# Optimization experiments

Hardware: AMD Instinct MI355X
Metric: run time of the kernel (lower is better)

## Reference

```python
"""Hybrid streaming-encoder residual block (parallel head groups, Hymba-style).

One trunk layer:
  h  = x + W_out [ DiffAttn(group A heads) ; ConformerConv(group B channels) ]( RMSNorm(x) )
  y  = h + SwiGLU( RMSNorm(h) )
A single combined input projection produces the q/k/v columns of the
differential-attention head group and the GLU pointwise columns of the
Conformer-convolution channel group; both group outputs are concatenated and
passed through a single output projection (which also serves as the final
pointwise projection of the convolution module).

Inputs:  x (BATCH, SEQ, D_MODEL) float32, per-layer weights stacked on a leading DEPTH axis.
Output:  (BATCH, SEQ, D_MODEL)
"""
import math
import jax, jax.numpy as jnp
from jax import lax
import numpy as np

D_MODEL = 2048
BATCH = 4
SEQ = 8192
DEPTH = 1

CHUNK = 64
Q_BLOCK = 128
ATT_HEADS = 4
ATT_HEAD_DIM = 128
ATT_V_DIM = 2 * ATT_HEAD_DIM
ATT_WIDTH = ATT_HEADS * ATT_V_DIM
ROPE_THETA = 10000.0
CONV_CH = D_MODEL - ATT_WIDTH
CONV_WIDTH = 31
QK_COLS = ATT_HEADS * 2 * ATT_HEAD_DIM
IN_COLS = 2 * QK_COLS + ATT_WIDTH + 2 * CONV_CH
MIX_WIDTH = ATT_WIDTH + CONV_CH
FFN_HIDDEN = int(math.ceil(8 * D_MODEL / 3 / 256) * 256)
EPS = 1e-6
LN_EPS = 1e-5


def rms_norm(x, g, eps=EPS):
    xf = x.astype(jnp.float32)
    y = xf * lax.rsqrt(jnp.mean(xf * xf, axis=-1, keepdims=True) + eps)
    return (y * g.astype(jnp.float32)).astype(x.dtype)


def layer_norm(x, g, b, eps=LN_EPS):
    xf = x.astype(jnp.float32)
    mu = jnp.mean(xf, axis=-1, keepdims=True)
    var = jnp.mean(jnp.square(xf - mu), axis=-1, keepdims=True)
    y = (xf - mu) * lax.rsqrt(var + eps)
    return (y * g.astype(jnp.float32) + b.astype(jnp.float32)).astype(x.dtype)


def rope_tables(seq, dim):
    inv_freq = ROPE_THETA ** (-jnp.arange(0, dim, 2, dtype=jnp.float32) / dim)
    ang = jnp.arange(seq, dtype=jnp.float32)[:, None] * inv_freq[None, :]
    ang = jnp.concatenate([ang, ang], axis=-1)
    return jnp.cos(ang), jnp.sin(ang)


def apply_rope(t, cos, sin):
    half = t.shape[-1] // 2
    t1, t2 = t[..., :half], t[..., half:]
    rot = jnp.concatenate([-t2, t1], axis=-1)
    c = cos[None, :, None, None, :].astype(t.dtype)
    s = sin[None, :, None, None, :].astype(t.dtype)
    return t * c + rot * s


def diff_attention(q, k, v, lam):
    """q,k: (B,S,H,2,d) ; v: (B,S,H,E) ; lam: scalar. Block-causal chunk mask."""
    B, S, H, _, d = q.shape
    E = v.shape[-1]
    nb = S // Q_BLOCK
    scale = 1.0 / math.sqrt(d)
    qb = q.reshape(B, nb, Q_BLOCK, H, 2, d).transpose(1, 0, 2, 3, 4, 5)
    key_chunk = jnp.arange(S) // CHUNK

    def one_block(args):
        q_blk, i = args
        q_chunk = (i * Q_BLOCK + jnp.arange(Q_BLOCK)) // CHUNK
        s = jnp.einsum('bqhcd,bkhcd->bhcqk', q_blk, k).astype(jnp.float32) * scale
        mask = key_chunk[None, :] <= q_chunk[:, None]
        s = jnp.where(mask[None, None, None], s, -jnp.inf)
        p = jax.nn.softmax(s, axis=-1)
        w = p[:, :, 0] - lam * p[:, :, 1]
        return jnp.einsum('bhqk,bkhe->bqhe', w.astype(v.dtype), v)

    out = lax.map(one_block, (qb, jnp.arange(nb)))
    return out.transpose(1, 0, 2, 3, 4).reshape(B, S, H, E)


def causal_depthwise_conv(u, w, b):
    y = lax.conv_general_dilated(
        u, w.astype(u.dtype), window_strides=(1,), padding=[(CONV_WIDTH - 1, 0)],
        dimension_numbers=('NWC', 'WIO', 'NWC'), feature_group_count=u.shape[-1])
    return y + b.astype(u.dtype)


def setup_inputs(seed: int = 0) -> dict:
    key = jax.random.key(seed)
    ks = jax.random.split(key, 20)
    f32 = jnp.float32
    L = DEPTH
    d = ATT_HEAD_DIM
    nrm = lambda k, shape, s: jax.random.normal(k, shape, f32) * s
    return {
        "x": jax.random.normal(ks[0], (BATCH, SEQ, D_MODEL), f32),
        "norm1_g": 1.0 + nrm(ks[1], (L, D_MODEL), 0.02),
        "w_in": nrm(ks[2], (L, D_MODEL, IN_COLS), D_MODEL ** -0.5),
        "q_norm_g": 1.0 + nrm(ks[3], (L, d), 0.02),
        "k_norm_g": 1.0 + nrm(ks[4], (L, d), 0.02),
        "lambda_q1": nrm(ks[5], (L, d), 0.1),
        "lambda_k1": nrm(ks[6], (L, d), 0.1),
        "lambda_q2": nrm(ks[7], (L, d), 0.1),
        "lambda_k2": nrm(ks[8], (L, d), 0.1),
        "subln_g": 1.0 + nrm(ks[9], (L, ATT_V_DIM), 0.02),
        "conv_w": nrm(ks[10], (L, CONV_WIDTH, 1, CONV_CH), CONV_WIDTH ** -0.5),
        "conv_b": nrm(ks[11], (L, CONV_CH), 0.02),
        "conv_ln_g": 1.0 + nrm(ks[12], (L, CONV_CH), 0.02),
        "conv_ln_b": nrm(ks[13], (L, CONV_CH), 0.02),
        "w_out": nrm(ks[14], (L, MIX_WIDTH, D_MODEL), MIX_WIDTH ** -0.5),
        "norm2_g": 1.0 + nrm(ks[15], (L, D_MODEL), 0.02),
        "w_gate": nrm(ks[16], (L, D_MODEL, FFN_HIDDEN), D_MODEL ** -0.5),
        "w_up": nrm(ks[17], (L, D_MODEL, FFN_HIDDEN), D_MODEL ** -0.5),
        "w_down": nrm(ks[18], (L, FFN_HIDDEN, D_MODEL), FFN_HIDDEN ** -0.5),
    }


def reference(x, norm1_g, w_in, q_norm_g, k_norm_g, lambda_q1, lambda_k1,
              lambda_q2, lambda_k2, subln_g, conv_w, conv_b, conv_ln_g,
              conv_ln_b, w_out, norm2_g, w_gate, w_up, w_down):
    B, S, D = x.shape
    H, d = ATT_HEADS, ATT_HEAD_DIM
    cos, sin = rope_tables(S, d)
    h = x
    for l in range(DEPTH):
        lambda_init = 0.8 - 0.6 * math.exp(-0.3 * l)
        xn = rms_norm(h, norm1_g[l])
        proj = jnp.einsum('bsd,dn->bsn', xn, w_in[l].astype(xn.dtype))
        q, k, v, ga, gg = jnp.split(
            proj, np.cumsum([QK_COLS, QK_COLS, ATT_WIDTH, CONV_CH]).tolist(), axis=-1)
        q = q.reshape(B, S, H, 2, d)
        k = k.reshape(B, S, H, 2, d)
        v = v.reshape(B, S, H, ATT_V_DIM)
        q = apply_rope(rms_norm(q, q_norm_g[l]), cos, sin)
        k = apply_rope(rms_norm(k, k_norm_g[l]), cos, sin)
        lam = (jnp.exp(jnp.sum(lambda_q1[l].astype(jnp.float32) * lambda_k1[l].astype(jnp.float32)))
               - jnp.exp(jnp.sum(lambda_q2[l].astype(jnp.float32) * lambda_k2[l].astype(jnp.float32)))
               + lambda_init)
        att = diff_attention(q, k, v, lam)
        att = rms_norm(att, subln_g[l]) * (1.0 - lambda_init)
        att = att.reshape(B, S, ATT_WIDTH)
        u = ga * jax.nn.sigmoid(gg)
        u = causal_depthwise_conv(u, conv_w[l], conv_b[l])
        u = jax.nn.silu(layer_norm(u, conv_ln_g[l], conv_ln_b[l]))
        mixed = jnp.concatenate([att, u], axis=-1)
        h = h + jnp.einsum('bsm,md->bsd', mixed, w_out[l].astype(mixed.dtype))
        hn = rms_norm(h, norm2_g[l])
        a = jnp.einsum('bsd,df->bsf', hn, w_gate[l].astype(hn.dtype))
        bu = jnp.einsum('bsd,df->bsf', hn, w_up[l].astype(hn.dtype))
        h = h + jnp.einsum('bsf,fd->bsd', jax.nn.silu(a) * bu, w_down[l].astype(hn.dtype))
    return h
```

## Files before the change

### kernel.hip

```cpp
#include <hip/hip_runtime.h>
#include <hip/hip_cooperative_groups.h>
#include <cstdio>
#include <cstdint>
namespace pg8 {
#define PG8_LAS __attribute__((address_space(3)))
typedef unsigned short bf16_t;
typedef short bf16x8 __attribute__((ext_vector_type(8)));
typedef float f32x4 __attribute__((ext_vector_type(4)));
typedef unsigned u32x4 __attribute__((ext_vector_type(4)));
constexpr int BM = 256, BK = 64, HALF = 128, HTB = HALF * BK * 2  , STAGE_BYTES = 8 * HTB, NXCD = 8, WGM = 8;

__host__ __device__ __forceinline__ int lds_byte(int r, int c) { const int st = (r >> 4) * 2 + (c >> 5), rr = r & 15, cc = c & 31, ob = rr * 64 + cc * 2; return st * 1024 + (ob ^ (((ob >> 9) & 1) << 5)); }
__host__ __device__ __forceinline__ void stage_rc(int b, int& R, int& C) { const int st = b / 1024, sb = b % 1024, swz = sb ^ (((sb >> 9) & 1) << 5); R = (st >> 1) * 16 + swz / 64; C = (st & 1) * 32 + (swz % 64) / 2; }
__host__ __device__ __forceinline__ int perm32(int rho) { const int n = rho >> 4, i = rho & 15; return 8 * (i >> 2) + 4 * n + (i & 3); }

struct Unit { int pm, pn; };
struct Gemm { const bf16_t* A; const bf16_t* Bt; int M, N, K; };

struct StaticOrder {
    int nM, nN, nwg, G, c, rep;
    __host__ __device__ void init(int M, int N, int G_, int c_) { nM = M / BM; nN = N / BM; nwg = nM * nN; G = G_; c = c_; rep = 1; }
    __host__ __device__ bool next(int i, Unit& u) const {
        if (rep > 1) { const int cnt = (nwg - c + G - 1) / G; if (i >= cnt * rep) return false; i = i % cnt; }
        const long L = (long)i * G + c; if (L >= nwg) return false;
// ... 115 lines not shown
#pragma unroll
                for (int bj = 0; bj < 2; ++bj)
#pragma unroll
                    for (int n = 0; n < 2; ++n) { const f32x4 h = *(const f32x4*)(base + off + bj * HALF + n * 16) + acc[ai][bj][m][n];
                        *(f32x4*)(out + off + bj * HALF + n * 16) = h; ss += (h[0] * h[0] + h[1] * h[1]) + (h[2] * h[2] + h[3] * h[3]);
                        unsigned long long w = (unsigned long long)cvt_pk_bf16(h[0], h[1]) | ((unsigned long long)cvt_pk_bf16(h[2], h[3]) << 32);
                        *(unsigned long long*)(hb + off + bj * HALF + n * 16) = w; }
                ss += __shfl_xor(ss, 16); ss += __shfl_xor(ss, 32);
                if (fq == 0) red[(ai * HALF + wr * 64 + m * 16 + fr) * 4 + wc] = ss; }
        asm volatile("s_waitcnt lgkmcnt(0)" ::: "memory"); __builtin_amdgcn_s_barrier(); asm volatile("" ::: "memory");
        { const int t = threadIdx.x; if (t < 256) { const f32x4 p = *(const PG8_LAS f32x4*)(red + t * 4); rss[(size_t)(u.pm * BM + t) * 8 + u.pn] = (p[0] + p[1]) + (p[2] + p[3]); } }
        asm volatile("s_waitcnt lgkmcnt(0)" ::: "memory"); __builtin_amdgcn_s_barrier(); asm volatile("" ::: "memory");
    }
};
struct OrderRs : StaticOrder {
    const float* rsv; int wr_, lane_;
    mutable float a0, a1, b0, b1; mutable int n_ready;
    __device__ __forceinline__ void a_ready(const Unit& u) const {
        const float* p = rsv + u.pm * BM + wr_ * 64 + lane_;
        if (n_ready & 1) { b0 = p[0]; b1 = p[HALF]; } else { a0 = p[0]; a1 = p[HALF]; }
        ++n_ready;
    }
};
struct EpiSwiGLUP {
    static constexpr bool PERM = true, AFTER_DRAIN = false;
    bf16_t* O; int ldc; const OrderRs* S; mutable int n_done;
    __device__ __forceinline__ void operator()(const f32x4 (&acc)[2][2][4][2], const Unit& u, int wr, int wc, int fr, int fq) const {
        const int row0 = u.pm * BM + wr * 64 + fr; bf16_t* base = O + u.pn * 128 + wc * 32 + 8 * fq;
        const bool par = (n_done & 1) != 0; ++n_done;
        const float r0 = par ? S->b0 : S->a0, r1 = par ? S->b1 : S->a1;
#pragma unroll
        for (int ai = 0; ai < 2; ++ai)
#pragma unroll
            for (int m = 0; m < 4; ++m) { const int row = row0 + ai * HALF + m * 16; bf16_t* rowp = base + (size_t)row * ldc;
                const float rs = __builtin_bit_cast(float, __builtin_amdgcn_ds_bpermute((m * 16 + fr) << 2, __builtin_bit_cast(int, ai ? r1 : r0)));
                f32x4 v[2];
#pragma unroll
                for (int n = 0; n < 2; ++n) { const f32x4 a = acc[ai][0][m][n] * rs, b = acc[ai][1][m][n] * rs;
                    v[n] = (f32x4){a[0] * sigmoid_fast(a[0]) * b[0], a[1] * sigmoid_fast(a[1]) * b[1], a[2] * sigmoid_fast(a[2]) * b[2], a[3] * sigmoid_fast(a[3]) * b[3]}; }
                *(u32x4*)rowp = pack8(v[0], v[1]); }
    }
};
struct EpiResNorm2 {
    static constexpr bool PERM = true, AFTER_DRAIN = false;
    const float* base; float* out; bf16_t* hb; float* rss; int ldc; PG8_LAS float* red;
    __device__ __forceinline__ void operator()(const f32x4 (&acc)[2][2][4][2], const Unit& u, int wr, int wc, int fr, int fq) const {
        const int row0 = u.pm * BM + wr * 64 + fr, col0 = u.pn * BM + wc * 32 + 8 * fq;
#pragma unroll
        for (int ai = 0; ai < 2; ++ai)
#pragma unroll
            for (int m = 0; m < 4; ++m) { const int row = row0 + ai * HALF + m * 16; const size_t off = (size_t)row * ldc + col0; float ss = 0.f;
#pragma unroll
                for (int bj = 0; bj < 2; ++bj) { const f32x4 h0 = *(const f32x4*)(base + off + bj * HALF) + acc[ai][bj][m][0], h1 = *(const f32x4*)(base + off + bj * HALF + 4) + acc[ai][bj][m][1];
                    ss += ((h0[0] * h0[0] + h0[1] * h0[1]) + (h0[2] * h0[2] + h0[3] * h0[3])) + ((h1[0] * h1[0] + h1[1] * h1[1]) + (h1[2] * h1[2] + h1[3] * h1[3]));
                    *(u32x4*)(hb + off + bj * HALF) = pack8(h0, h1); }
                ss += __shfl_xor(ss, 16); ss += __shfl_xor(ss, 32);
                if (fq == 0) red[(ai * HALF + wr * 64 + m * 16 + fr) * 4 + wc] = ss; }
        asm volatile("s_waitcnt lgkmcnt(0)" ::: "memory"); __builtin_amdgcn_s_barrier(); asm volatile("" ::: "memory");
        { const int t = threadIdx.x; if (t < 256) { const f32x4 p = *(const PG8_LAS f32x4*)(red + t * 4); rss[(size_t)(u.pm * BM + t) * 8 + u.pn] = (p[0] + p[1]) + (p[2] + p[3]); } }
        asm volatile("s_waitcnt lgkmcnt(0)" ::: "memory"); __builtin_amdgcn_s_barrier(); asm volatile("" ::: "memory");
    }
};
struct EpiResB {
    static constexpr bool PERM = true, AFTER_DRAIN = false;
    const bf16_t* hb; float* out; int ldc;
    __device__ __forceinline__ void operator()(const f32x4 (&acc)[2][2][4][2], const Unit& u, int wr, int wc, int fr, int fq) const {
        const int row0 = u.pm * BM + wr * 64 + fr, col0 = u.pn * BM + wc * 32 + 8 * fq;
#pragma unroll
        for (int ai = 0; ai < 2; ++ai)
#pragma unroll
            for (int m = 0; m < 4; ++m) { const size_t off = (size_t)(row0 + ai * HALF + m * 16) * ldc + col0;
#pragma unroll
                for (int bj = 0; bj < 2; ++bj) { const u32x4 w = *(const u32x4*)(hb + off + bj * HALF);
                    const f32x4 h0 = {__builtin_bit_cast(float, w.x << 16), __builtin_bit_cast(float, w.x & 0xffff0000u), __builtin_bit_cast(float, w.y << 16), __builtin_bit_cast(float, w.y & 0xffff0000u)};
                    const f32x4 h1 = {__builtin_bit_cast(float, w.z << 16), __builtin_bit_cast(float, w.z & 0xffff0000u), __builtin_bit_cast(float, w.w << 16), __builtin_bit_cast(float, w.w & 0xffff0000u)};
                    *(f32x4*)(out + off + bj * HALF) = h0 + acc[ai][bj][m][0]; *(f32x4*)(out + off + bj * HALF + 4) = h1 + acc[ai][bj][m][1]; } }
    }
};
struct EpiRes {
    static constexpr bool PERM = false, AFTER_DRAIN = false;
    const float* base; float* out; int ldc;
    __device__ __forceinline__ void operator()(const f32x4 (&acc)[2][2][4][2], const Unit& u, int wr, int wc, int fr, int fq) const {
        const int row0 = u.pm * BM + wr * 64 + fr, col0 = u.pn * BM + wc * 32 + 4 * fq;
#pragma unroll
        for (int ai = 0; ai < 2; ++ai)
#pragma unroll
            for (int m = 0; m < 4; ++m) { const size_t off = (size_t)(row0 + ai * HALF + m * 16) * ldc + col0;
#pragma unroll
                for (int bj = 0; bj < 2; ++bj)
#pragma unroll
                    for (int n = 0; n < 2; ++n) { const f32x4 b = *(const f32x4*)(base + off + bj * HALF + n * 16); *(f32x4*)(out + off + bj * HALF + n * 16) = b + acc[ai][bj][m][n]; } }
    }
};
template <class Epi, class Sched, bool ALIGN_EPI = false, bool SP2 = false>
__device__ __forceinline__ void gemm_phase(PG8_LAS unsigned char* lds, const Gemm g, const Sched& S, const Epi& E) {
    const int tid = threadIdx.x, wid = __builtin_amdgcn_readfirstlane(tid >> 6), lane = tid & 63, wr = wid >> 2, wc = wid & 3, fr = lane & 15, fq = lane >> 4;
    const int K = g.K, nt = K / BK;
    unsigned voffA[2], voffB[2];
#pragma unroll
    for (int i = 0; i < 2; ++i) { int R, C; stage_rc(tid * 16 + i * 8192, R, C); const int Rb = Epi::PERM ? ((R & ~31) + perm32(R & 31)) : R;
        voffA[i] = (unsigned)(R * K + C) * 2u; voffB[i] = (unsigned)(Rb * K + C) * 2u; }
    const size_t kstep = (size_t)(BK * 2);
    const size_t hstep = (size_t)HALF * K * 2;
    const size_t tstep = 2 * hstep;
    const unsigned ldsw = (unsigned)wid * 1024u;
    const int aoff = lds_byte(wr * 64 + fr, fq * 8), boff = lds_byte(wc * 32 + fr, fq * 8);
// ... 60 lines not shown
            PG8_LDB(B1, 0, 1); PG8_STAGE(PG8_SB(0, 0), b2, voffB);
            PG8_BAR; PG8_WAIT_L(0); PG8_MMA(0, 1, At, B1); PG8_BAR;
            PG8_LDA(At, 0, 1); PG8_STAGE(PG8_SA(0, 0), a2, voffA);
            PG8_BAR; PG8_WAIT_L(0); PG8_MMA(1, 0, At, B0); PG8_BAR; PG8_SCHED;
            PG8_STAGE(PG8_SB(0, 1), b2 + hstep, voffB);
            PG8_WAIT_V(6); PG8_BAR; PG8_MMA(1, 1, At, B1); PG8_BAR;
            PG8_LDB(B0, 1, 0); PG8_SCHED; PG8_LDA(At, 1, 0); PG8_STAGE(PG8_SA(0, 1), a2 + hstep, voffA);
            PG8_WAIT_L(8); PG8_BAR; PG8_WAIT_L(0); PG8_MMA(0, 0, At, B0); PG8_BAR; PG8_SCHED;
            PG8_LDB(B1, 1, 1); PG8_STAGE(PG8_SB(1, 0), b3, voffB);
            PG8_BAR; PG8_WAIT_L(0); PG8_MMA(0, 1, At, B1); PG8_BAR;
            PG8_LDA(At, 1, 1); PG8_STAGE(PG8_SA(1, 0), a3, voffA);
            PG8_BAR; PG8_WAIT_L(0); PG8_MMA(1, 0, At, B0); PG8_BAR; PG8_SCHED;
            PG8_STAGE(PG8_SB(1, 1), b3 + hstep, voffB);
            PG8_WAIT_V(6); PG8_BAR; PG8_MMA(1, 1, At, B1); PG8_BAR;
            }
        }
        if constexpr (ALIGN_EPI) { if (wr == 0) PG8_BAR; }
        if constexpr (!Epi::AFTER_DRAIN) { E(acc, cur, wr, wc, fr, fq); S.done(cur); }
        if (!has_next) break;
#pragma unroll
        for (int a = 0; a < 2; ++a)
#pragma unroll
            for (int b = 0; b < 2; ++b)
#pragma unroll
                for (int m = 0; m < 4; ++m)
#pragma unroll
                    for (int n = 0; n < 2; ++n) acc[a][b][m][n] = (f32x4){0.f, 0.f, 0.f, 0.f};
        cur = nxt; cA = nA; cB = nB; ++ui;
        if constexpr (ALIGN_EPI) { if (wr == 1) PG8_BAR; }
    }
    PG8_WAIT_V(0);
    if constexpr (!ALIGN_EPI) { if (wr == 0) PG8_BAR; }
    PG8_BAR;
    if constexpr (Epi::AFTER_DRAIN) { E.fused(acc, cur, wr, wc, fr, fq, lds, wid, lane); S.done(cur); }
#undef PG8_SA
#undef PG8_SB
#undef PG8_STAGE
#undef PG8_LDA
#undef PG8_LDB
#undef PG8_MMA
#undef PG8_WAIT_V
#undef PG8_WAIT_L
#undef PG8_BAR
#undef PG8_SCHED
}
}
constexpr int BATCH = 4, SEQ = 8192, DM = 2048, M_TOK = BATCH * SEQ;
constexpr int NHEAD = 4, HD = 128, VD = 256, ATT_W = 1024, CONV_CH = 1024, CONV_W = 31, IN_COLS = 5120, FFN = 5632;
constexpr float EPS_RMS = 1e-6f, EPS_LN = 1e-5f, LAMBDA_INIT = 0.2f;
constexpr float QSCALE = 0.08838834764831845f * 1.4426950408889634f;
constexpr int NTHREADS = 512, NWAVES = 8;

constexpr size_t MiB = 1u << 20;
constexpr size_t WS_COS = 1 * MiB, WS_SIN = 3 * MiB, WS_RSS = 5 * MiB, WS_RS = 6 * MiB;
constexpr size_t WS_WIN = 8 * MiB;
constexpr size_t WS_WV = 24 * MiB;
constexpr size_t WS_WOUT = 28 * MiB;
constexpr size_t WS_WGU = 36 * MiB;
constexpr size_t WS_WDN = 80 * MiB;
constexpr size_t WS_XN = 104 * MiB;
constexpr size_t WS_Q = 232 * MiB, WS_K = 296 * MiB, WS_VT = 360 * MiB, WS_U = 424 * MiB, WS_MIX = 488 * MiB;
constexpr size_t WS_ACT = 232 * MiB;
constexpr size_t WS_END = 616 * MiB;

#define LAS __attribute__((address_space(3)))
typedef unsigned short bf16;
typedef unsigned v4u __attribute__((ext_vector_type(4)));
typedef unsigned v2u __attribute__((ext_vector_type(2)));
typedef float f32x4 __attribute__((ext_vector_type(4)));
typedef float f32x2 __attribute__((ext_vector_type(2)));
typedef short bf16x8 __attribute__((ext_vector_type(8)));
typedef float f32x16 __attribute__((ext_vector_type(16)));
constexpr int LDS_BYTES = 131072 + 4096 + 64;
constexpr int MISC_OFF = 131072, BARST_OFF = 131072 + 4096;
constexpr size_t WS_BAR = 0, BAR_ZERO_BYTES = 16384;

__device__ __forceinline__ unsigned f2bf(float f) { unsigned u = __builtin_bit_cast(unsigned, f); return (u + 0x7fffu + ((u >> 16) & 1u)) >> 16; }
__device__ __forceinline__ unsigned pk2(float lo, float hi) { return pg8::cvt_pk_bf16(lo, hi); }
__device__ __forceinline__ float bflo(unsigned w) { return __builtin_bit_cast(float, w << 16); }
__device__ __forceinline__ float bfhi(unsigned w) { return __builtin_bit_cast(float, w & 0xffff0000u); }
__device__ __forceinline__ float wave_sum(float v) {
#pragma unroll
    for (int o = 1; o < 64; o <<= 1) v += __shfl_xor(v, o);
    return v;
}
__device__ __forceinline__ float wave_max(float v) {
#pragma unroll
    for (int o = 1; o < 64; o <<= 1) v = fmaxf(v, __shfl_xor(v, o));
    return v;
}
#define LDS_WAIT() asm volatile("s_waitcnt lgkmcnt(0)" ::: "memory")

__device__ __forceinline__ void transpose_item(const float* W, int K, int N, int k0, int n0, bf16* dst, const float* kscale, LAS unsigned char* scr, int lane) {
    const int r = lane >> 4, c = lane & 15;
    f32x4 v[16];
#pragma unroll
    for (int j = 0; j < 8; ++j)
#pragma unroll
        for (int p = 0; p < 2; ++p) v[2 * j + p] = *(const f32x4*)(W + (size_t)(k0 + 8 * j + 2 * r + p) * N + n0 + 4 * c);
#pragma unroll
    for (int j = 0; j < 8; ++j) { const int k = 8 * j + 2 * r; float s0 = 1.0f, s1 = 1.0f; if (kscale) { const f32x2 sc = *(const f32x2*)(kscale + k0 + k); s0 = sc.x; s1 = sc.y; }
#pragma unroll
        for (int i = 0; i < 4; ++i) { const int n = 4 * c + i; *(LAS unsigned*)(scr + n * 128 + ((j ^ (c & 7)) << 4) + 4 * r) = pk2(v[2 * j][i] * s0, v[2 * j + 1][i] * s1); } }
    LDS_WAIT(); asm volatile("" ::: "memory");
    const int rr = lane >> 3, cc = lane & 7;
#pragma unroll
    for (int j = 0; j < 8; ++j) { const int n = 8 * j + rr; const v4u o = *(const LAS v4u*)(scr + n * 128 + ((cc ^ ((n >> 2) & 7)) << 4)); *(v4u*)(dst + (size_t)n * K + k0 + 8 * cc) = o; }
    LDS_WAIT(); asm volatile("" ::: "memory");
}
__device__ __forceinline__ void rms_load_gain(const float* g, f32x4 (&gg)[8], int lane) {
#pragma unroll
    for (int j = 0; j < 8; ++j) gg[j] = *(const f32x4*)(g + 256 * j + 8 * (lane & 31) + 4 * (lane >> 5));
}
__device__ __forceinline__ void rms_row_to_bf16(const float* xrow, const f32x4 (&gg)[8], bf16* orow, int lane) {
    const int lo = lane & 31, hi = lane >> 5;
    const f32x4* xr = (const f32x4*)xrow + 2 * lo + hi;
    f32x4 v[8]; float s = 0.f;
#pragma unroll
    for (int j = 0; j < 8; ++j) { v[j] = xr[64 * j]; s += (v[j].x * v[j].x + v[j].y * v[j].y) + (v[j].z * v[j].z + v[j].w * v[j].w); }
    const float rinv = 1.0f / sqrtf(wave_sum(s) * (1.f / DM) + EPS_RMS);
#pragma unroll
    for (int i = 0; i < 4; ++i) { v2u wa, wb;
        { const f32x4 x = v[2 * i], g = gg[2 * i]; wa.x = pk2(x.x * rinv * g.x, x.y * rinv * g.y); wa.y = pk2(x.z * rinv * g.z, x.w * rinv * g.w); }
        { const f32x4 x = v[2 * i + 1], g = gg[2 * i + 1]; wb.x = pk2(x.x * rinv * g.x, x.y * rinv * g.y); wb.y = pk2(x.z * rinv * g.z, x.w * rinv * g.w); }
        const auto rx = __builtin_amdgcn_permlane32_swap(wa.x, wb.x, false, false);
        const auto ry = __builtin_amdgcn_permlane32_swap(wa.y, wb.y, false, false);
        v4u w16; w16.x = rx[0]; w16.y = ry[0]; w16.z = rx[1]; w16.w = ry[1];
        *(v4u*)(orow + 256 * (2 * i + hi) + 8 * lo) = w16; }
}

struct Ptrs {
    const float *x, *norm1_g, *w_in, *q_norm_g, *k_norm_g, *lq1, *lk1, *lq2, *lk2, *subln_g, *conv_w, *conv_b, *conv_ln_g, *conv_ln_b, *w_out, *norm2_g, *w_gate, *w_up, *w_down;
    float* out;
    bf16 *Wt_in, *Wt_v, *Wt_out, *Wt_gu, *Wt_dn, *XN, *Q, *K, *VT, *U, *MIX, *ACT;
    float *COS, *SIN, *RSS, *RS;
};

__device__ __forceinline__ void p0_prologue(const Ptrs& P, LAS unsigned char* lds, int gw, int NGW, int wave, int lane) {
    LAS unsigned char* scr = lds + wave * 16384;
    constexpr int I_IN = 32 * 80, I_OUT = 32 * 32, I_G = 32 * 88, I_D = 88 * 32;
    constexpr int NITEMS = I_IN + I_OUT + 2 * I_G + I_D;
    for (int it = gw; it < NITEMS; it += NGW) {
        int r = it;
        if (r < I_IN) { const int kb = r / 80, n0 = (r % 80) * 64; bf16* dst;
            if (n0 < 2048) dst = P.Wt_in + (size_t)n0 * DM;
            else if (n0 < 3072) dst = P.Wt_v + (size_t)(n0 - 2048) * DM;
            else if (n0 < 4096) { const int ch = n0 - 3072; dst = P.Wt_in + (size_t)(2048 + (ch >> 7) * 256 + (ch & 127)) * DM; }
            else { const int ch = n0 - 4096; dst = P.Wt_in + (size_t)(2048 + (ch >> 7) * 256 + 128 + (ch & 127)) * DM; }
            transpose_item(P.w_in, DM, IN_COLS, kb * 64, n0, dst, nullptr, scr, lane); continue; }
        r -= I_IN;
        if (r < I_OUT) { const int kb = r / 32, n0 = (r % 32) * 64; transpose_item(P.w_out, DM, DM, kb * 64, n0, P.Wt_out + (size_t)n0 * DM, nullptr, scr, lane); continue; }
        r -= I_OUT;
        if (r < I_G) { const int kb = r / 88, n0 = (r % 88) * 64; transpose_item(P.w_gate, DM, FFN, kb * 64, n0, P.Wt_gu + (size_t)((n0 >> 7) * 256 + (n0 & 127)) * DM, P.norm2_g, scr, lane); continue; }
        r -= I_G;
        if (r < I_G) { const int kb = r / 88, n0 = (r % 88) * 64; transpose_item(P.w_up, DM, FFN, kb * 64, n0, P.Wt_gu + (size_t)((n0 >> 7) * 256 + 128 + (n0 & 127)) * DM, P.norm2_g, scr, lane); continue; }
        r -= I_G;
        { const int kb = r / 32, n0 = (r % 32) * 64; transpose_item(P.w_down, FFN, DM, kb * 64, n0, P.Wt_dn + (size_t)n0 * FFN, nullptr, scr, lane); }
    }
    { f32x4 gg[8]; rms_load_gain(P.norm1_g, gg, lane);
      for (int m = gw; m < M_TOK; m += NGW) rms_row_to_bf16(P.x + (size_t)m * DM, gg, P.XN + (size_t)m * DM, lane); }
    for (int i = gw * 64 + lane; i < SEQ * 64; i += NGW * 64) {
        const int pos = i >> 6, j = i & 63;
        const float inv = (float)exp2(-(double)j * (13.287712379549449 / 64.0));
        const float ang = (float)pos * inv;
        double rev = (double)ang * 0.15915494309189535; rev -= rint(rev);
        const float fr = (float)rev;
        P.COS[i] = __builtin_amdgcn_cosf(fr); P.SIN[i] = __builtin_amdgcn_sinf(fr);
    }
}

__device__ __forceinline__ void p2_qk_norm_rope(const Ptrs& P, int gw, int NGW, int lane) {
    const int sub = lane & 7, grp = lane >> 3;
    f32x4 gq[4], gk[4];
#pragma unroll
    for (int i = 0; i < 4; ++i) { const int o = sub * 8 + (i & 1) * 4 + (i >> 1) * 64; gq[i] = *(const f32x4*)(P.q_norm_g + o); gk[i] = *(const f32x4*)(P.k_norm_g + o); }
    for (int row = gw; row < M_TOK; row += NGW) {
        bf16* pq = P.Q + (size_t)row * 1024 + grp * 128 + sub * 8; bf16* pk = P.K + (size_t)row * 1024 + grp * 128 + sub * 8;
        const v4u q1 = *(const v4u*)pq, q2 = *(const v4u*)(pq + 64), k1 = *(const v4u*)pk, k2 = *(const v4u*)(pk + 64);
        const int pos = row & (SEQ - 1);
        const f32x4 c0 = *(const f32x4*)(P.COS + pos * 64 + sub * 8), c1 = *(const f32x4*)(P.COS + pos * 64 + sub * 8 + 4);
        const f32x4 s0 = *(const f32x4*)(P.SIN + pos * 64 + sub * 8), s1 = *(const f32x4*)(P.SIN + pos * 64 + sub * 8 + 4);
#pragma unroll
        for (int which = 0; which < 2; ++which) {
            const v4u r1 = which ? k1 : q1, r2 = which ? k2 : q2;
            float t1[8], t2[8];
#pragma unroll
            for (int j = 0; j < 4; ++j) { t1[2 * j] = bflo(r1[j]); t1[2 * j + 1] = bfhi(r1[j]); t2[2 * j] = bflo(r2[j]); t2[2 * j + 1] = bfhi(r2[j]); }
            float ss = 0.f;
#pragma unroll
            for (int j = 0; j < 8; ++j) ss += t1[j] * t1[j] + t2[j] * t2[j];
            ss += __shfl_xor(ss, 1); ss += __shfl_xor(ss, 2); ss += __shfl_xor(ss, 4);
            const float rinv = (1.0f / sqrtf(ss * (1.f / HD) + EPS_RMS)) * (which ? 1.0f : QSCALE);
            float o1[8], o2[8];
#pragma unroll
            for (int j = 0; j < 8; ++j) {
                const float cc = j < 4 ? c0[j & 3] : c1[j & 3], sn = j < 4 ? s0[j & 3] : s1[j & 3];
                const float ga = which ? (j < 4 ? gk[0][j & 3] : gk[1][j & 3]) : (j < 4 ? gq[0][j & 3] : gq[1][j & 3]);
                const float gb = which ? (j < 4 ? gk[2][j & 3] : gk[3][j & 3]) : (j < 4 ? gq[2][j & 3] : gq[3][j & 3]);
                const float n1 = t1[j] * rinv * ga, n2 = t2[j] * rinv * gb;
                o1[j] = n1 * cc - n2 * sn; o2[j] = n2 * cc + n1 * sn;
            }
            v4u w1, w2;
#pragma unroll
            for (int j = 0; j < 4; ++j) { w1[j] = pk2(o1[2 * j], o1[2 * j + 1]); w2[j] = pk2(o2[2 * j], o2[2 * j + 1]); }
            bf16* p = which ? pk : pq;
            *(v4u*)p = w1; *(v4u*)(p + 64) = w2;
        }
    }
}

__device__ __forceinline__ void glds16c(const void* sbase, unsigned voff, unsigned lds_dst) {
    unsigned keep;
    asm volatile("s_mov_b32 %0, m0\n\ts_mov_b32 m0, %3\n\ts_nop 0\n\tglobal_load_lds_dwordx4 %1, %2\n\ts_mov_b32 m0, %0" : "=&s"(keep) : "v"(voff), "s"(sbase), "s"(lds_dst) : "memory");
// ... 238 lines not shown
        if (sum == G) break;
        __builtin_amdgcn_s_sleep(1);
        if ((++sp & 255u) == 0u) { if (xb_ld(&bar[XB_TMO])) break; if (sp > XB_SPIN_CAP) { atomicAdd(&bar[XB_TMO], 1u); break; } }
    }
    nloc = mine > 0u ? mine : 1u; nx = cnt > 0u ? cnt : 1u;
}

__device__ __forceinline__ void xcd_barrier(const XcdBarrier& b) {
    asm volatile("s_waitcnt vmcnt(0)" ::: "memory");
    __syncthreads();
    if (threadIdx.x == 0) {
        unsigned* bar = b.bar;
        __builtin_amdgcn_s_waitcnt(0);
        unsigned nloc = b.st[0], nx = b.st[1];
        if (nloc == 0u) { xcd_barrier_complete(bar, b.x, nloc, nx); b.st[0] = nloc; b.st[1] = nx; }
        const unsigned old = xb_add(&bar[XB_XSUB(b.x)], 1u);
        const unsigned gen = old / nloc;
        if (old + 1u == (gen + 1u) * nloc) {
            __builtin_amdgcn_fence(__ATOMIC_RELEASE, "agent");
            asm volatile("s_waitcnt vmcnt(0)" ::: "memory");
            const unsigned og = xb_add(&bar[XB_TOP], 1u);
            const unsigned tg = og / nx;
            if (og + 1u == (tg + 1u) * nx) xb_add(&bar[XB_TOPGEN], 1u);
            else XB_SPIN(xb_ld(&bar[XB_TOPGEN]) == tg, bar);
            __builtin_amdgcn_fence(__ATOMIC_ACQUIRE, "agent");
            xb_add(&bar[XB_XGEN(b.x)], 1u);
            asm volatile("s_waitcnt vmcnt(0)" ::: "memory");
        } else {
            XB_SPIN(xb_ld(&bar[XB_XGEN(b.x)]) == gen, bar);
            __builtin_amdgcn_fence(__ATOMIC_ACQUIRE, "agent");
            asm volatile("s_waitcnt vmcnt(0)" ::: "memory");
        }
    }
    __syncthreads();
}

struct Args { const float* in[19]; float* out; unsigned char* ws; int ph_lo, ph_hi; };
constexpr int N_PHASES = 8;

__global__ void __launch_bounds__(NTHREADS) mega_fwd(Args args) {
    extern __shared__ __attribute__((aligned(16))) unsigned char lds_raw[];
    LAS unsigned char* lds = (LAS unsigned char*)lds_raw;
    const int tid = threadIdx.x, lane = tid & 63, wave = __builtin_amdgcn_readfirstlane(tid >> 6);
    const int G = gridDim.x, bx = blockIdx.x;
    const int vcu = (G % 8 == 0) ? (bx % 8) * (G / 8) + bx / 8 : bx;
    const int gw = vcu * NWAVES + wave, NGW = G * NWAVES;
    unsigned char* ws = args.ws;
#define MAKE_P() Ptrs P; { unsigned char* w_ = args.ws; asm volatile("" : "+s"(w_)); \
    P.x = args.in[0]; P.norm1_g = args.in[1]; P.w_in = args.in[2]; P.q_norm_g = args.in[3]; P.k_norm_g = args.in[4]; P.lq1 = args.in[5]; P.lk1 = args.in[6]; P.lq2 = args.in[7]; P.lk2 = args.in[8]; \
    P.subln_g = args.in[9]; P.conv_w = args.in[10]; P.conv_b = args.in[11]; P.conv_ln_g = args.in[12]; P.conv_ln_b = args.in[13]; P.w_out = args.in[14]; P.norm2_g = args.in[15]; \
    P.w_gate = args.in[16]; P.w_up = args.in[17]; P.w_down = args.in[18]; P.out = args.out; \
    P.Wt_in = (bf16*)(w_ + WS_WIN); P.Wt_v = (bf16*)(w_ + WS_WV); P.Wt_out = (bf16*)(w_ + WS_WOUT); P.Wt_gu = (bf16*)(w_ + WS_WGU); P.Wt_dn = (bf16*)(w_ + WS_WDN); \
    P.XN = (bf16*)(w_ + WS_XN); P.Q = (bf16*)(w_ + WS_Q); P.K = (bf16*)(w_ + WS_K); P.VT = (bf16*)(w_ + WS_VT); P.U = (bf16*)(w_ + WS_U); P.MIX = (bf16*)(w_ + WS_MIX); P.ACT = (bf16*)(w_ + WS_ACT); \
    P.COS = (float*)(w_ + WS_COS); P.SIN = (float*)(w_ + WS_SIN); P.RSS = (float*)(w_ + WS_RSS); P.RS = (float*)(w_ + WS_RS); }
    const int lo = args.ph_lo, hi = args.ph_hi;
    if (tid < 2) ((volatile LAS unsigned*)(lds + BARST_OFF))[tid] = 0u;
    __syncthreads();
    XcdBarrier gbar = xcd_barrier_post((unsigned*)(ws + WS_BAR), (volatile LAS unsigned*)(lds + BARST_OFF));
#ifndef PHASE_MASK
#define PHASE_MASK 0xff
#endif
#define IN(k) (((PHASE_MASK >> (k)) & 1) && lo <= (k) && (k) < hi)
#ifndef REP3
#define REP3 1
#endif
#ifndef REP6
#define REP6 1
#endif
#ifndef REP1
#define REP1 1
#endif
#define SEAM(k) do { if (IN(k) && IN((k) + 1)) { if (args.ph_hi > 1000) cooperative_groups::this_grid().sync(); else xcd_barrier(gbar); } } while (0)

    if (IN(0)) { MAKE_P(); p0_prologue(P, lds, gw, NGW, wave, lane); }
    SEAM(0);
    if (IN(1)) {
        MAKE_P();
        { pg8::Gemm g{P.XN, P.Wt_in, M_TOK, 4096, DM}; pg8::StaticOrder S; S.init(M_TOK, 4096, G, bx); S.rep = REP1; pg8::EpiProj E{P.Q, P.K, P.U};
          pg8::gemm_phase<pg8::EpiProj, pg8::StaticOrder, true, true>(lds, g, S, E); }
        { pg8::Gemm g{P.Wt_v, P.XN, 1024, M_TOK, DM}; pg8::StaticOrder S; S.init(1024, M_TOK, G, bx); pg8::EpiPlain E{P.VT, M_TOK};
          pg8::gemm_phase<pg8::EpiPlain, pg8::StaticOrder, true, true>(lds, g, S, E); }
    }
    SEAM(1);
    if (IN(2)) { MAKE_P(); p2_qk_norm_rope(P, gw, NGW, lane); }
    SEAM(2);
    if (IN(3)) {
        MAKE_P();
#ifndef NO_CONV
        p3_conv(P, lds, bx, G, tid, wave, lane);
#endif
        float lam, negMb;
        { const float a = P.lq1[lane] * P.lk1[lane] + P.lq1[lane + 64] * P.lk1[lane + 64], c = P.lq2[lane] * P.lk2[lane] + P.lq2[lane + 64] * P.lk2[lane + 64];
          lam = expf(wave_sum(a)) - expf(wave_sum(c)) + LAMBDA_INIT;
          const float gq = wave_max(fmaxf(fabsf(P.q_norm_g[lane]), fabsf(P.q_norm_g[lane + 64]))), gk = wave_max(fmaxf(fabsf(P.k_norm_g[lane]), fabsf(P.k_norm_g[lane + 64])));
          negMb = -(gq * gk * 11.313708498984761f * 1.4426950408889634f * 1.01f);
          lam = __builtin_bit_cast(float, __builtin_amdgcn_readfirstlane(__builtin_bit_cast(int, lam))); negMb = __builtin_bit_cast(float, __builtin_amdgcn_readfirstlane(__builtin_bit_cast(int, negMb))); }
#ifndef NO_ATT
        if (tid < 64) *(LAS f32x4*)(lds + MISC_OFF + 3072 + tid * 16) = *(const f32x4*)(P.subln_g + tid * 4);
        __syncthreads();
        for (int item = vcu; item < 512; item += G) {
            const int bh = item >> 5, pair = item & 31;
            for (int half = 0; half < 2 * REP3; ++half)
                att::attn_block(lds, P, bh >> 2, bh & 3, (half & 1) ? pair : 63 - pair, negMb, lam, tid, wave, lane);
        }
#endif
    }
    SEAM(3);
    if (IN(4)) { MAKE_P(); pg8::Gemm g{P.MIX, P.Wt_out, M_TOK, DM, DM}; pg8::StaticOrder S; S.init(M_TOK, DM, G, bx); pg8::EpiResNorm2 E{P.x, P.out, P.XN, P.RSS, DM, (LAS float*)(lds + MISC_OFF)};
        pg8::gemm_phase<pg8::EpiResNorm2, pg8::StaticOrder, true, true>(lds, g, S, E); }
    SEAM(4);
    if (IN(5)) { MAKE_P(); const int i = (vcu * NWAVES + wave) * 64 + lane;
        if (i < M_TOK) { const f32x4 p0 = *(const f32x4*)(P.RSS + (size_t)i * 8), p1 = *(const f32x4*)(P.RSS + (size_t)i * 8 + 4);
            P.RS[i] = 1.0f / sqrtf((((p0[0] + p0[1]) + (p0[2] + p0[3])) + ((p1[0] + p1[1]) + (p1[2] + p1[3]))) * (1.0f / DM) + EPS_RMS); } }
    SEAM(5);
    if (IN(6)) { MAKE_P(); pg8::Gemm g{P.XN, P.Wt_gu, M_TOK, 2 * FFN, DM}; pg8::OrderRs S; S.init(M_TOK, 2 * FFN, G, bx); S.rsv = P.RS; S.wr_ = wave >> 2; S.lane_ = lane; S.a0 = S.a1 = S.b0 = S.b1 = 0.f; S.n_ready = 0; pg8::EpiSwiGLUP E{P.ACT, FFN, &S, 0};
        pg8::gemm_phase<pg8::EpiSwiGLUP, pg8::OrderRs, true, true>(lds, g, S, E); }
    SEAM(6);
    if (IN(7)) { MAKE_P(); pg8::Gemm g{P.ACT, P.Wt_dn, M_TOK, DM, FFN}; pg8::StaticOrder S; S.init(M_TOK, DM, G, bx); pg8::EpiResB E{P.XN, P.out, DM};
        pg8::gemm_phase<pg8::EpiResB, pg8::StaticOrder, true, true>(lds, g, S, E); }
#undef IN
#undef SEAM
}

#ifndef MK_MULTI
#define MK_MULTI 0
#endif
extern "C" void kernel_launch(void* const* d_in, const int* in_sizes, int n_in, void* d_out, int out_size, void* d_ws, size_t ws_size, hipStream_t stream) {
    static int grid = 0;
    if (grid == 0) {
        if (n_in != 19 || ws_size < WS_END) { fprintf(stderr, "kernel_launch: unexpected n_in %d / ws %zu\n", n_in, ws_size); grid = -1; return; }
        int dev = 0, cus = 0, per_cu = 0;
        hipGetDevice(&dev); hipDeviceGetAttribute(&cus, hipDeviceAttributeMultiprocessorCount, dev);
        if (hipFuncSetAttribute((const void*)mega_fwd, hipFuncAttributeMaxDynamicSharedMemorySize, LDS_BYTES) != hipSuccess) { fprintf(stderr, "kernel_launch: hipFuncSetAttribute failed\n"); }
        if (hipOccupancyMaxActiveBlocksPerMultiprocessor(&per_cu, (const void*)mega_fwd, NTHREADS, LDS_BYTES) != hipSuccess || per_cu < 1) { fprintf(stderr, "kernel_launch: occupancy query says %d\n", per_cu); per_cu = 1; }
        (void)hipGetLastError();
        grid = cus * per_cu;
        fprintf(stderr, "kernel_launch: grid %d (cus %d x %d)\n", grid, cus, per_cu);
    }
    if (grid < 0) return;
    if (hipMemsetAsync((char*)d_ws + WS_BAR, 0, BAR_ZERO_BYTES, stream) != hipSuccess) { fprintf(stderr, "kernel_launch: hipMemsetAsync failed\n"); return; }
    Args a{};
    for (int i = 0; i < 19; ++i) a.in[i] = (const float*)d_in[i];
    a.out = (float*)d_out; a.ws = (unsigned char*)d_ws;
#if MK_MULTI
    for (int ph = 0; ph < N_PHASES; ++ph) { a.ph_lo = ph; a.ph_hi = ph + 1; hipLaunchKernelGGL(mega_fwd, dim3(grid), dim3(NTHREADS), LDS_BYTES, stream, a); }
#else
    a.ph_lo = 0; a.ph_hi = N_PHASES;
    void* kargs[] = {(void*)&a};
    hipError_t e = hipLaunchCooperativeKernel((const void*)mega_fwd, dim3(grid), dim3(NTHREADS), kargs, LDS_BYTES, stream);
    if (e != hipSuccess) fprintf(stderr, "kernel_launch: cooperative launch failed: %s (grid %d)\n", hipGetErrorString(e), grid);
#endif
}
```

Before: 3.650 ms.

## Defer input RMSNorm scaling into projection epilogues and read residual from bf16

The prologue stores unnormalized x as bf16 with a per-row inverse RMS, and the norm gain is folded into the transposed input projection weights. The QKV/GLU and V^T GEMM epilogues apply the row scale, and the output-projection residual epilogue reads the bf16 x copy instead of the fp32 input. This removes the fp32 residual reload and some prologue arithmetic. In exchange the residual is rounded to bf16, and bf16 quantization now happens before normalization.

```diff
diff --git a/kernel.hip b/kernel.hip
--- a/kernel.hip
+++ b/kernel.hip
@@ -191,6 +191,79 @@
             for (int m = 0; m < 4; ++m) { const int row = row0 + ai * HALF + m * 16; const size_t off = (size_t)row * ldc + col0; float ss = 0.f;
 #pragma unroll
                 for (int bj = 0; bj < 2; ++bj) { const f32x4 h0 = *(const f32x4*)(base + off + bj * HALF) + acc[ai][bj][m][0], h1 = *(const f32x4*)(base + off + bj * HALF + 4) + acc[ai][bj][m][1];
+                    ss += ((h0[0] * h0[0] + h0[1] * h0[1]) + (h0[2] * h0[2] + h0[3] * h0[3])) + ((h1[0] * h1[0] + h1[1] * h1[1]) + (h1[2] * h1[2] + h1[3] * h1[3]));
+                    *(u32x4*)(hb + off + bj * HALF) = pack8(h0, h1); }
+                ss += __shfl_xor(ss, 16); ss += __shfl_xor(ss, 32);
+                if (fq == 0) red[(ai * HALF + wr * 64 + m * 16 + fr) * 4 + wc] = ss; }
+        asm volatile("s_waitcnt lgkmcnt(0)" ::: "memory"); __builtin_amdgcn_s_barrier(); asm volatile("" ::: "memory");
+        { const int t = threadIdx.x; if (t < 256) { const f32x4 p = *(const PG8_LAS f32x4*)(red + t * 4); rss[(size_t)(u.pm * BM + t) * 8 + u.pn] = (p[0] + p[1]) + (p[2] + p[3]); } }
+        asm volatile("s_waitcnt lgkmcnt(0)" ::: "memory"); __builtin_amdgcn_s_barrier(); asm volatile("" ::: "memory");
+    }
+};
+struct EpiProjP {
+    static constexpr bool PERM = true, AFTER_DRAIN = false;
+    bf16_t *Q, *K, *U; const OrderRs* S; mutable int n_done;
+    __device__ __forceinline__ void operator()(const f32x4 (&acc)[2][2][4][2], const Unit& u, int wr, int wc, int fr, int fq) const {
+        const int row0 = u.pm * BM + wr * 64 + fr;
+        const bool par = (n_done & 1) != 0; ++n_done;
+        const float r0 = par ? S->b0 : S->a0, r1 = par ? S->b1 : S->a1;
+        float rs8[8];
+#pragma unroll
+        for (int i = 0; i < 8; ++i) rs8[i] = __builtin_bit_cast(float, __builtin_amdgcn_ds_bpermute(((i & 3) * 16 + fr) << 2, __builtin_bit_cast(int, (i >> 2) ? r1 : r0)));
+        if (u.pn < 8) {
+            bf16_t* base = (u.pn < 4 ? Q : K) + (u.pn & 3) * 256 + wc * 32 + 8 * fq;
+#pragma unroll
+            for (int ai = 0; ai < 2; ++ai)
+#pragma unroll
+                for (int m = 0; m < 4; ++m) { bf16_t* rowp = base + (size_t)(row0 + ai * HALF + m * 16) * 1024; const float rs = rs8[ai * 4 + m];
+#pragma unroll
+                    for (int bj = 0; bj < 2; ++bj) *(u32x4*)(rowp + bj * HALF) = pack8(acc[ai][bj][m][0] * rs, acc[ai][bj][m][1] * rs); }
+        } else {
+            bf16_t* base = U + (u.pn - 8) * 128 + wc * 32 + 8 * fq;
+#pragma unroll
+            for (int ai = 0; ai < 2; ++ai)
+#pragma unroll
+                for (int m = 0; m < 4; ++m) { bf16_t* rowp = base + (size_t)(row0 + ai * HALF + m * 16) * 1024; const float rs = rs8[ai * 4 + m];
+                    f32x4 v[2];
+#pragma unroll
+                    for (int n = 0; n < 2; ++n) { const f32x4 a = acc[ai][0][m][n] * rs, g = acc[ai][1][m][n] * rs;
+                        v[n] = (f32x4){a[0] * sigmoid_fast(g[0]), a[1] * sigmoid_fast(g[1]), a[2] * sigmoid_fast(g[2]), a[3] * sigmoid_fast(g[3])}; }
+                    *(u32x4*)rowp = pack8(v[0], v[1]); }
+        }
+    }
+};
+struct EpiPlainC {
+    static constexpr bool PERM = true, AFTER_DRAIN = false;
+    bf16_t* O; int ldc; const float* rsv;
+    __device__ __forceinline__ void operator()(const f32x4 (&acc)[2][2][4][2], const Unit& u, int wr, int wc, int fr, int fq) const {
+        const int row0 = u.pm * BM + wr * 64 + fr, col0 = u.pn * BM + wc * 32 + 8 * fq; bf16_t* base = O + col0;
+        f32x4 rc[2][2];
+#pragma unroll
+        for (int bj = 0; bj < 2; ++bj)
+#pragma unroll
+            for (int n = 0; n < 2; ++n) rc[bj][n] = *(const f32x4*)(rsv + col0 + bj * HALF + 4 * n);
+#pragma unroll
+        for (int ai = 0; ai < 2; ++ai)
+#pragma unroll
+            for (int m = 0; m < 4; ++m) { bf16_t* rowp = base + (size_t)(row0 + ai * HALF + m * 16) * ldc;
+#pragma unroll
+                for (int bj = 0; bj < 2; ++bj) *(u32x4*)(rowp + bj * HALF) = pack8(acc[ai][bj][m][0] * rc[bj][0], acc[ai][bj][m][1] * rc[bj][1]); }
+    }
+};
+struct EpiResNorm3 {
+    static constexpr bool PERM = true, AFTER_DRAIN = false;
+    bf16_t* hb; float* rss; int ldc; PG8_LAS float* red;
+    __device__ __forceinline__ void operator()(const f32x4 (&acc)[2][2][4][2], const Unit& u, int wr, int wc, int fr, int fq) const {
+        const int row0 = u.pm * BM + wr * 64 + fr, col0 = u.pn * BM + wc * 32 + 8 * fq;
+#pragma unroll
+        for (int ai = 0; ai < 2; ++ai)
+#pragma unroll
+            for (int m = 0; m < 4; ++m) { const int row = row0 + ai * HALF + m * 16; const size_t off = (size_t)row * ldc + col0; float ss = 0.f;
+#pragma unroll
+                for (int bj = 0; bj < 2; ++bj) { const u32x4 w = *(const u32x4*)(hb + off + bj * HALF);
+                    const f32x4 x0 = {__builtin_bit_cast(float, w.x << 16), __builtin_bit_cast(float, w.x & 0xffff0000u), __builtin_bit_cast(float, w.y << 16), __builtin_bit_cast(float, w.y & 0xffff0000u)};
+                    const f32x4 x1 = {__builtin_bit_cast(float, w.z << 16), __builtin_bit_cast(float, w.z & 0xffff0000u), __builtin_bit_cast(float, w.w << 16), __builtin_bit_cast(float, w.w & 0xffff0000u)};
+                    const f32x4 h0 = x0 + acc[ai][bj][m][0], h1 = x1 + acc[ai][bj][m][1];
                     ss += ((h0[0] * h0[0] + h0[1] * h0[1]) + (h0[2] * h0[2] + h0[3] * h0[3])) + ((h1[0] * h1[0] + h1[1] * h1[1]) + (h1[2] * h1[2] + h1[3] * h1[3]));
                     *(u32x4*)(hb + off + bj * HALF) = pack8(h0, h1); }
                 ss += __shfl_xor(ss, 16); ss += __shfl_xor(ss, 32);
@@ -357,7 +430,7 @@
 constexpr int NTHREADS = 512, NWAVES = 8;
 
 constexpr size_t MiB = 1u << 20;
-constexpr size_t WS_COS = 1 * MiB, WS_SIN = 3 * MiB, WS_RSS = 5 * MiB, WS_RS = 6 * MiB;
+constexpr size_t WS_COS = 1 * MiB, WS_SIN = 3 * MiB, WS_RSS = 5 * MiB, WS_RS = 6 * MiB, WS_RS1 = 7 * MiB;
 constexpr size_t WS_WIN = 8 * MiB;
 constexpr size_t WS_WV = 24 * MiB;
 constexpr size_t WS_WOUT = 28 * MiB;
@@ -434,11 +507,29 @@
         *(v4u*)(orow + 256 * (2 * i + hi) + 8 * lo) = w16; }
 }
 
+__device__ __forceinline__ void x_row_to_bf16(const float* xrow, bf16* orow, float* rs, int lane) {
+    const int lo = lane & 31, hi = lane >> 5;
+    const f32x4* xr = (const f32x4*)xrow + 2 * lo + hi;
+    f32x4 v[8]; float s = 0.f;
+#pragma unroll
+    for (int j = 0; j < 8; ++j) { v[j] = xr[64 * j]; s += (v[j].x * v[j].x + v[j].y * v[j].y) + (v[j].z * v[j].z + v[j].w * v[j].w); }
+    const float rinv = 1.0f / sqrtf(wave_sum(s) * (1.f / DM) + EPS_RMS);
+    if (lane == 0) *rs = rinv;
+#pragma unroll
+    for (int i = 0; i < 4; ++i) { v2u wa, wb;
+        { const f32x4 x = v[2 * i]; wa.x = pk2(x.x, x.y); wa.y = pk2(x.z, x.w); }
+        { const f32x4 x = v[2 * i + 1]; wb.x = pk2(x.x, x.y); wb.y = pk2(x.z, x.w); }
+        const auto rx = __builtin_amdgcn_permlane32_swap(wa.x, wb.x, false, false);
+        const auto ry = __builtin_amdgcn_permlane32_swap(wa.y, wb.y, false, false);
+        v4u w16; w16.x = rx[0]; w16.y = ry[0]; w16.z = rx[1]; w16.w = ry[1];
+        *(v4u*)(orow + 256 * (2 * i + hi) + 8 * lo) = w16; }
+}
+
 struct Ptrs {
     const float *x, *norm1_g, *w_in, *q_norm_g, *k_norm_g, *lq1, *lk1, *lq2, *lk2, *subln_g, *conv_w, *conv_b, *conv_ln_g, *conv_ln_b, *w_out, *norm2_g, *w_gate, *w_up, *w_down;
     float* out;
     bf16 *Wt_in, *Wt_v, *Wt_out, *Wt_gu, *Wt_dn, *XN, *Q, *K, *VT, *U, *MIX, *ACT;
-    float *COS, *SIN, *RSS, *RS;
+    float *COS, *SIN, *RSS, *RS, *RS1;
 };
 
 __device__ __forceinline__ void p0_prologue(const Ptrs& P, LAS unsigned char* lds, int gw, int NGW, int wave, int lane) {
@@ -452,7 +543,7 @@
             else if (n0 < 3072) dst = P.Wt_v + (size_t)(n0 - 2048) * DM;
             else if (n0 < 4096) { const int ch = n0 - 3072; dst = P.Wt_in + (size_t)(2048 + (ch >> 7) * 256 + (ch & 127)) * DM; }
             else { const int ch = n0 - 4096; dst = P.Wt_in + (size_t)(2048 + (ch >> 7) * 256 + 128 + (ch & 127)) * DM; }
-            transpose_item(P.w_in, DM, IN_COLS, kb * 64, n0, dst, nullptr, scr, lane); continue; }
+            transpose_item(P.w_in, DM, IN_COLS, kb * 64, n0, dst, P.norm1_g, scr, lane); continue; }
         r -= I_IN;
         if (r < I_OUT) { const int kb = r / 32, n0 = (r % 32) * 64; transpose_item(P.w_out, DM, DM, kb * 64, n0, P.Wt_out + (size_t)n0 * DM, nullptr, scr, lane); continue; }
         r -= I_OUT;
@@ -462,8 +553,7 @@
         r -= I_G;
         { const int kb = r / 32, n0 = (r % 32) * 64; transpose_item(P.w_down, FFN, DM, kb * 64, n0, P.Wt_dn + (size_t)n0 * FFN, nullptr, scr, lane); }
     }
-    { f32x4 gg[8]; rms_load_gain(P.norm1_g, gg, lane);
-      for (int m = gw; m < M_TOK; m += NGW) rms_row_to_bf16(P.x + (size_t)m * DM, gg, P.XN + (size_t)m * DM, lane); }
+    for (int m = gw; m < M_TOK; m += NGW) x_row_to_bf16(P.x + (size_t)m * DM, P.XN + (size_t)m * DM, P.RS1 + m, lane);
     for (int i = gw * 64 + lane; i < SEQ * 64; i += NGW * 64) {
         const int pos = i >> 6, j = i & 63;
         const float inv = (float)exp2(-(double)j * (13.287712379549449 / 64.0));
@@ -808,7 +898,7 @@
     P.w_gate = args.in[16]; P.w_up = args.in[17]; P.w_down = args.in[18]; P.out = args.out; \
     P.Wt_in = (bf16*)(w_ + WS_WIN); P.Wt_v = (bf16*)(w_ + WS_WV); P.Wt_out = (bf16*)(w_ + WS_WOUT); P.Wt_gu = (bf16*)(w_ + WS_WGU); P.Wt_dn = (bf16*)(w_ + WS_WDN); \
     P.XN = (bf16*)(w_ + WS_XN); P.Q = (bf16*)(w_ + WS_Q); P.K = (bf16*)(w_ + WS_K); P.VT = (bf16*)(w_ + WS_VT); P.U = (bf16*)(w_ + WS_U); P.MIX = (bf16*)(w_ + WS_MIX); P.ACT = (bf16*)(w_ + WS_ACT); \
-    P.COS = (float*)(w_ + WS_COS); P.SIN = (float*)(w_ + WS_SIN); P.RSS = (float*)(w_ + WS_RSS); P.RS = (float*)(w_ + WS_RS); }
+    P.COS = (float*)(w_ + WS_COS); P.SIN = (float*)(w_ + WS_SIN); P.RSS = (float*)(w_ + WS_RSS); P.RS = (float*)(w_ + WS_RS); P.RS1 = (float*)(w_ + WS_RS1); }
     const int lo = args.ph_lo, hi = args.ph_hi;
     if (tid < 2) ((volatile LAS unsigned*)(lds + BARST_OFF))[tid] = 0u;
     __syncthreads();
@@ -832,10 +922,11 @@
     SEAM(0);
     if (IN(1)) {
         MAKE_P();
-        { pg8::Gemm g{P.XN, P.Wt_in, M_TOK, 4096, DM}; pg8::StaticOrder S; S.init(M_TOK, 4096, G, bx); S.rep = REP1; pg8::EpiProj E{P.Q, P.K, P.U};
-          pg8::gemm_phase<pg8::EpiProj, pg8::StaticOrder, true, true>(lds, g, S, E); }
-        { pg8::Gemm g{P.Wt_v, P.XN, 1024, M_TOK, DM}; pg8::StaticOrder S; S.init(1024, M_TOK, G, bx); pg8::EpiPlain E{P.VT, M_TOK};
-          pg8::gemm_phase<pg8::EpiPlain, pg8::StaticOrder, true, true>(lds, g, S, E); }
+        { pg8::Gemm g{P.XN, P.Wt_in, M_TOK, 4096, DM}; pg8::OrderRs S; S.init(M_TOK, 4096, G, bx); S.rsv = P.RS1; S.wr_ = wave >> 2; S.lane_ = lane; S.a0 = S.a1 = S.b0 = S.b1 = 0.f; S.n_ready = 0;
+          pg8::EpiProjP E{P.Q, P.K, P.U, &S, 0};
+          pg8::gemm_phase<pg8::EpiProjP, pg8::OrderRs, true, true>(lds, g, S, E); }
+        { pg8::Gemm g{P.Wt_v, P.XN, 1024, M_TOK, DM}; pg8::StaticOrder S; S.init(1024, M_TOK, G, bx); pg8::EpiPlainC E{P.VT, M_TOK, P.RS1};
+          pg8::gemm_phase<pg8::EpiPlainC, pg8::StaticOrder, true, true>(lds, g, S, E); }
     }
     SEAM(1);
     if (IN(2)) { MAKE_P(); p2_qk_norm_rope(P, gw, NGW, lane); }
@@ -862,8 +953,8 @@
 #endif
     }
     SEAM(3);
-    if (IN(4)) { MAKE_P(); pg8::Gemm g{P.MIX, P.Wt_out, M_TOK, DM, DM}; pg8::StaticOrder S; S.init(M_TOK, DM, G, bx); pg8::EpiResNorm2 E{P.x, P.out, P.XN, P.RSS, DM, (LAS float*)(lds + MISC_OFF)};
-        pg8::gemm_phase<pg8::EpiResNorm2, pg8::StaticOrder, true, true>(lds, g, S, E); }
+    if (IN(4)) { MAKE_P(); pg8::Gemm g{P.MIX, P.Wt_out, M_TOK, DM, DM}; pg8::StaticOrder S; S.init(M_TOK, DM, G, bx); pg8::EpiResNorm3 E{P.XN, P.RSS, DM, (LAS float*)(lds + MISC_OFF)};
+        pg8::gemm_phase<pg8::EpiResNorm3, pg8::StaticOrder, true, true>(lds, g, S, E); }
     SEAM(4);
     if (IN(5)) { MAKE_P(); const int i = (vcu * NWAVES + wave) * 64 + lane;
         if (i < M_TOK) { const f32x4 p0 = *(const f32x4*)(P.RSS + (size_t)i * 8), p1 = *(const f32x4*)(P.RSS + (size_t)i * 8 + 4);
```

After: 3.616 ms, median of 3. About the same (-0.9%).
